# Kernel optimization log

Hardware: AMD Instinct MI355X
Metric: run time of the kernel (lower is better)

## Reference

```python
"""Bidirectional hybrid encoder trunk: 2 layers of Hymba-style parallel head groups.

Each layer: x <- x + W_out( concat_g[ silu(z_g) * mixer_g(RMSNorm(x) W_in) ] ), followed by a
final RMSNorm. The single combined input projection W_in is partitioned among four
head groups (256 channels each):
  A  Conformer convolution module (GLU -> depthwise conv width 31 -> LayerNorm -> swish)
  B  short gated convolution  B * conv3(C * x)
  C  sliding-window grouped-query attention (+-128 tokens), rotary, per-head sink logit
  D  2-D neighbourhood attention on a (ROWS x 64) token grid with learned 2-D relative bias
Inputs:  x (BATCH, SEQ, D_MODEL) float32 plus per-layer parameters stacked on a leading DEPTH axis.
Output:  (BATCH, SEQ, D_MODEL).
"""
import jax, jax.numpy as jnp
from jax import lax
import numpy as np

D_MODEL = 1024
BATCH = 4
SEQ = 4096
DEPTH = 2

GRID_W = 64
D_GROUP = 256
N_GROUPS = 4
D_MIX = N_GROUPS * D_GROUP
HEAD_DIM = 64
CONV_A_WIDTH = 31
CONV_B_WIDTH = 3
SWA_Q_HEADS = D_GROUP // HEAD_DIM
SWA_KV_HEADS = 2
SWA_WINDOW = 128
SWA_BLOCK = 128
NA_HEADS = D_GROUP // HEAD_DIM
NA_KH_MAX = 8
NA_KW = 16
ROPE_THETA = 10000.0
EPS = 1e-6
NEG_INF = -1e30

SPLIT_SIZES = (
    D_GROUP, D_GROUP, D_GROUP,
    D_GROUP, D_GROUP, D_GROUP, D_GROUP,
    SWA_Q_HEADS * HEAD_DIM, SWA_KV_HEADS * HEAD_DIM,
    SWA_KV_HEADS * HEAD_DIM, D_GROUP,
    NA_HEADS * HEAD_DIM, NA_HEADS * HEAD_DIM,
    NA_HEADS * HEAD_DIM, D_GROUP,
)
D_IN = sum(SPLIT_SIZES)


def rmsnorm(x, g):
    x32 = x.astype(jnp.float32)
    y = x32 * lax.rsqrt(jnp.mean(x32 * x32, axis=-1, keepdims=True) + EPS)
    return y.astype(x.dtype) * g


def layernorm(x, g, b):
    x32 = x.astype(jnp.float32)
    mu = jnp.mean(x32, axis=-1, keepdims=True)
    xc = x32 - mu
    y = xc * lax.rsqrt(jnp.mean(xc * xc, axis=-1, keepdims=True) + EPS)
    return y.astype(x.dtype) * g + b


def depthwise_conv(x, w):
    """Centred depthwise conv over positions. x (B, S, C), w (width, C)."""
    width, ch = w.shape
    pad = (width - 1) // 2
    return lax.conv_general_dilated(
        x, w[:, None, :], window_strides=(1,), padding=[(pad, pad)],
        dimension_numbers=("NWC", "WIO", "NWC"), feature_group_count=ch)


def rope(x, pos):
    """Rotary (rotate-half form, full head dim). x (B, S, H, D), pos (S,) float32."""
    d = x.shape[-1]
    inv_freq = ROPE_THETA ** (-jnp.arange(0, d, 2, dtype=jnp.float32) / d)
    ang = pos[:, None] * inv_freq[None, :]
    cos = jnp.cos(ang)[None, :, None, :].astype(x.dtype)
    sin = jnp.sin(ang)[None, :, None, :].astype(x.dtype)
    x1, x2 = x[..., : d // 2], x[..., d // 2:]
    return jnp.concatenate([x1 * cos - x2 * sin, x2 * cos + x1 * sin], axis=-1)


def conformer_conv(u, v, conv_w, conv_b, ln_g, ln_b):
    """Conformer conv module up to the final pointwise projection (held by W_out)."""
    h = u * jax.nn.sigmoid(v)
    h = depthwise_conv(h, conv_w) + conv_b
    h = layernorm(h, ln_g, ln_b)
    return jax.nn.silu(h)


def short_gated_conv(bg, cg, xv, conv_w):
    """B * conv_w3(C * x), centred width-3 depthwise conv."""
    return bg * depthwise_conv(cg * xv, conv_w)


def window_gqa(q, k, v, sink):
    """Bidirectional sliding-window GQA with sink logit, banded 128-query blocks.
    q (B, S, Hq, D); k, v (B, S, Hkv, D); sink (Hq,). Returns (B, S, Hq*D)."""
    b, s, hq, d = q.shape
    hkv = k.shape[2]
    g = hq // hkv
    nb = s // SWA_BLOCK
    pos = jnp.arange(s, dtype=jnp.float32)
    q = rope(q, pos)
    k = rope(k, pos)
    qb = q.reshape(b, nb, SWA_BLOCK, hkv, g, d)
    pad = ((0, 0), (SWA_BLOCK, SWA_BLOCK), (0, 0), (0, 0))
    kp = jnp.pad(k, pad).reshape(b, nb + 2, SWA_BLOCK, hkv, d)
    vp = jnp.pad(v, pad).reshape(b, nb + 2, SWA_BLOCK, hkv, d)
    kw = jnp.concatenate([kp[:, :-2], kp[:, 1:-1], kp[:, 2:]], axis=2)
    vw = jnp.concatenate([vp[:, :-2], vp[:, 1:-1], vp[:, 2:]], axis=2)
    scores = jnp.einsum("bnqhgd,bnkhd->bnhgqk", qb, kw).astype(jnp.float32) * (d ** -0.5)
    blk = jnp.arange(nb)[:, None, None]
    qpos = blk * SWA_BLOCK + jnp.arange(SWA_BLOCK)[None, :, None]
    kpos = (blk - 1) * SWA_BLOCK + jnp.arange(3 * SWA_BLOCK)[None, None, :]
    valid = (jnp.abs(kpos - qpos) <= SWA_WINDOW) & (kpos >= 0) & (kpos < s)
    scores = jnp.where(valid[None, :, None, None], scores, NEG_INF)
    sink_col = jnp.broadcast_to(sink.astype(jnp.float32).reshape(1, 1, hkv, g, 1, 1),
                                scores.shape[:-1] + (1,))
    p = jax.nn.softmax(jnp.concatenate([scores, sink_col], axis=-1), axis=-1)[..., :-1]
    o = jnp.einsum("bnhgqk,bnkhd->bnqhgd", p.astype(v.dtype), vw)
    return o.reshape(b, s, hq * d)


def neighborhood_attn(q, k, v, rpb):
    """2-D neighbourhood attention over the (ROWS x GRID_W) grid, clamped windows of
    min(8, ROWS) x 16 keys, learned per-head 2-D relative bias.
    q, k, v (B, S, H, D); rpb (H, 2*NA_KH_MAX-1, 2*NA_KW-1). Returns (B, S, H*D)."""
    b, s, h, d = q.shape
    rows = s // GRID_W
    kh = min(NA_KH_MAX, rows)
    r = jnp.arange(rows)
    r0 = jnp.clip(r - kh // 2, 0, rows - kh)
    row_idx = r0[:, None] + jnp.arange(kh)[None, :]
    qg = q.reshape(b, rows, GRID_W, h, d)
    kg = jnp.take(k.reshape(b, rows, GRID_W, h, d), row_idx, axis=1)
    vg = jnp.take(v.reshape(b, rows, GRID_W, h, d), row_idx, axis=1)
    scores = jnp.einsum("brqhd,brikhd->brhqik", qg, kg).astype(jnp.float32) * (d ** -0.5)
    c = jnp.arange(GRID_W)
    c0 = jnp.clip(c - NA_KW // 2, 0, GRID_W - NA_KW)
    col_ok = (c[None, :] >= c0[:, None]) & (c[None, :] < c0[:, None] + NA_KW)
    dr = row_idx - r[:, None] + (NA_KH_MAX - 1)
    dc = jnp.clip(c[None, :] - c[:, None], -(NA_KW - 1), NA_KW - 1) + (NA_KW - 1)
    bias = jnp.take(rpb[:, dr], dc, axis=-1)
    bias = bias.transpose(1, 0, 3, 2, 4).astype(jnp.float32)
    scores = jnp.where(col_ok[:, None, :], scores + bias[None], NEG_INF)
    p = jax.nn.softmax(scores.reshape(b, rows, h, GRID_W, kh * GRID_W), axis=-1)
    p = p.reshape(scores.shape).astype(v.dtype)
    o = jnp.einsum("brhqik,brikhd->brqhd", p, vg)
    return o.reshape(b, s, h * d)


def hybrid_layer(x, norm_g, w_in, w_out, conv_a_w, conv_a_b, ln_a_g, ln_a_b,
                 conv_b_w, swa_sink, na_rpb):
    b, s, _ = x.shape
    h = rmsnorm(x, norm_g)
    proj = jnp.einsum("bsd,de->bse", h, w_in)
    split_points = np.cumsum(SPLIT_SIZES)[:-1].tolist()
    (a_u, a_v, a_z,
     b_b, b_c, b_x, b_z,
     c_q, c_k, c_v, c_z,
     d_q, d_k, d_v, d_z) = jnp.split(proj, split_points, axis=-1)
    y_a = conformer_conv(a_u, a_v, conv_a_w, conv_a_b, ln_a_g, ln_a_b) * jax.nn.silu(a_z)
    y_b = short_gated_conv(b_b, b_c, b_x, conv_b_w) * jax.nn.silu(b_z)
    y_c = window_gqa(c_q.reshape(b, s, SWA_Q_HEADS, HEAD_DIM),
                     c_k.reshape(b, s, SWA_KV_HEADS, HEAD_DIM),
                     c_v.reshape(b, s, SWA_KV_HEADS, HEAD_DIM), swa_sink) * jax.nn.silu(c_z)
    y_d = neighborhood_attn(d_q.reshape(b, s, NA_HEADS, HEAD_DIM),
                            d_k.reshape(b, s, NA_HEADS, HEAD_DIM),
                            d_v.reshape(b, s, NA_HEADS, HEAD_DIM), na_rpb) * jax.nn.silu(d_z)
    y = jnp.concatenate([y_a, y_b, y_c, y_d], axis=-1)
    return x + jnp.einsum("bse,ed->bsd", y, w_out)


def setup_inputs(seed: int = 0) -> dict:
    key = jax.random.key(seed)
    ks = jax.random.split(key, 12)
    f32 = jnp.float32
    x = jax.random.normal(ks[0], (BATCH, SEQ, D_MODEL), f32)
    norm_g = 1.0 + 0.05 * jax.random.normal(ks[1], (DEPTH, D_MODEL), f32)
    w_in = jax.random.normal(ks[2], (DEPTH, D_MODEL, D_IN), f32) * D_MODEL ** -0.5
    w_out = jax.random.normal(ks[3], (DEPTH, D_MIX, D_MODEL), f32) * D_MIX ** -0.5
    conv_a_w = jax.random.normal(ks[4], (DEPTH, CONV_A_WIDTH, D_GROUP), f32) * CONV_A_WIDTH ** -0.5
    conv_a_b = 0.02 * jax.random.normal(ks[5], (DEPTH, D_GROUP), f32)
    ln_a_g = 1.0 + 0.05 * jax.random.normal(ks[6], (DEPTH, D_GROUP), f32)
    ln_a_b = 0.02 * jax.random.normal(ks[7], (DEPTH, D_GROUP), f32)
    conv_b_w = jax.random.normal(ks[8], (DEPTH, CONV_B_WIDTH, D_GROUP), f32) * CONV_B_WIDTH ** -0.5
    swa_sink = jax.random.normal(ks[9], (DEPTH, SWA_Q_HEADS), f32)
    na_rpb = 0.1 * jax.random.normal(ks[10], (DEPTH, NA_HEADS, 2 * NA_KH_MAX - 1, 2 * NA_KW - 1), f32)
    final_norm_g = 1.0 + 0.05 * jax.random.normal(ks[11], (D_MODEL,), f32)
    return {"x": x, "norm_g": norm_g, "w_in": w_in, "w_out": w_out,
            "conv_a_w": conv_a_w, "conv_a_b": conv_a_b, "ln_a_g": ln_a_g, "ln_a_b": ln_a_b,
            "conv_b_w": conv_b_w, "swa_sink": swa_sink, "na_rpb": na_rpb,
            "final_norm_g": final_norm_g}


def reference(x, norm_g, w_in, w_out, conv_a_w, conv_a_b, ln_a_g, ln_a_b,
              conv_b_w, swa_sink, na_rpb, final_norm_g):
    for l in range(DEPTH):
        x = hybrid_layer(x, norm_g[l], w_in[l], w_out[l], conv_a_w[l], conv_a_b[l],
                         ln_a_g[l], ln_a_b[l], conv_b_w[l], swa_sink[l], na_rpb[l])
    return rmsnorm(x, final_norm_g)
```

## Files before the change

kernel.hip:

```cpp
#include <hip/hip_runtime.h>
#include <cstdio>
#include <cstdint>

#ifndef MK_N_LAUNCHES
#define MK_N_LAUNCHES 1
#endif

namespace pg8 {
#define PG8_LAS __attribute__((address_space(3)))
typedef unsigned short bf16_t;
typedef short bf16x8 __attribute__((ext_vector_type(8)));
typedef float f32x4 __attribute__((ext_vector_type(4)));
typedef unsigned u32x4 __attribute__((ext_vector_type(4)));
constexpr int BM = 256, BK = 64, HALF = 128, HTB = HALF * BK * 2  , STAGE_BYTES = 8 * HTB, NXCD = 8, WGM = 8;

__host__ __device__ __forceinline__ int lds_byte(int r, int c) { const int st = (r >> 4) * 2 + (c >> 5), rr = r & 15, cc = c & 31, ob = rr * 64 + cc * 2; return st * 1024 + (ob ^ (((ob >> 9) & 1) << 5)); }
__host__ __device__ __forceinline__ void stage_rc(int b, int& R, int& C) { const int st = b / 1024, sb = b % 1024, swz = sb ^ (((sb >> 9) & 1) << 5); R = (st >> 1) * 16 + swz / 64; C = (st & 1) * 32 + (swz % 64) / 2; }
__host__ __device__ __forceinline__ int perm32(int rho) { const int n = rho >> 4, i = rho & 15; return 8 * (i >> 2) + 4 * n + (i & 3); }

struct Unit { int pm, pn; };
struct Gemm { const bf16_t* A; const bf16_t* Bt; int M, N, K; };

struct StaticOrder {
    int nM, nN, nwg, G, c;
// ... 357 lines not shown
            for (int ai = 0; ai < 2; ++ai)
#pragma unroll
                for (int m = 0; m < 4; ++m) {
                    f32x4 o[2];
#pragma unroll
                    for (int n = 0; n < 2; ++n) { const f32x4 a = acc[ai][0][m][n] * rs[ai][m], b = acc[ai][1][m][n] * rs[ai][m];
#pragma unroll
                        for (int i = 0; i < 4; ++i) o[n][i] = pn < 2 ? a[i] * sigmoidf_(b[i]) : pn < 4 ? a[i] * b[i] : a[i] * siluf_(b[i]); }
                    *(v4u*)(O + (size_t)(row0 + ai * 128 + m * 16) * 256) = pack8(o[0], o[1]);
                }
        } else if (pn == 7) {
            bf16* O = IB + (size_t)IB_CQ * IB_ELEMS + 64 * wc + 8 * fq;
#pragma unroll
            for (int ai = 0; ai < 2; ++ai)
#pragma unroll
                for (int m = 0; m < 4; ++m) { const int row = row0 + ai * 128 + m * 16; const f32x4* rp = (const f32x4*)(rope + (size_t)(row & (SEQ - 1)) * 32 + 8 * fq);
                    f32x4 o1[2], o2[2];
#pragma unroll
                    for (int n = 0; n < 2; ++n) { const f32x4 cs0 = rp[2 * n], cs1 = rp[2 * n + 1]; const f32x4 x1 = acc[ai][0][m][n] * (QSCALE * rs[ai][m]), x2 = acc[ai][1][m][n] * (QSCALE * rs[ai][m]);
                        o1[n][0] = x1[0] * cs0[0] - x2[0] * cs0[1]; o2[n][0] = x2[0] * cs0[0] + x1[0] * cs0[1];
                        o1[n][1] = x1[1] * cs0[2] - x2[1] * cs0[3]; o2[n][1] = x2[1] * cs0[2] + x1[1] * cs0[3];
                        o1[n][2] = x1[2] * cs1[0] - x2[2] * cs1[1]; o2[n][2] = x2[2] * cs1[0] + x1[2] * cs1[1];
                        o1[n][3] = x1[3] * cs1[2] - x2[3] * cs1[3]; o2[n][3] = x2[3] * cs1[2] + x1[3] * cs1[3]; }
                    *(v4u*)(O + (size_t)row * 256) = pack8(o1[0], o1[1]); *(v4u*)(O + (size_t)row * 256 + 32) = pack8(o2[0], o2[1]);
                    asm volatile("" ::: "memory"); }
        } else if (pn == 8) {
            if (wc < 2) {
                bf16* O = IB + (size_t)IB_CKV * IB_ELEMS + 64 * wc + 8 * fq;
#pragma unroll
                for (int ai = 0; ai < 2; ++ai)
#pragma unroll
                    for (int m = 0; m < 4; ++m) { const int row = row0 + ai * 128 + m * 16; const f32x4* rp = (const f32x4*)(rope + (size_t)(row & (SEQ - 1)) * 32 + 8 * fq);
                        f32x4 o1[2], o2[2];
#pragma unroll
                        for (int n = 0; n < 2; ++n) { const f32x4 cs0 = rp[2 * n], cs1 = rp[2 * n + 1]; const f32x4 x1 = acc[ai][0][m][n] * rs[ai][m], x2 = acc[ai][1][m][n] * rs[ai][m];
                            o1[n][0] = x1[0] * cs0[0] - x2[0] * cs0[1]; o2[n][0] = x2[0] * cs0[0] + x1[0] * cs0[1];
                            o1[n][1] = x1[1] * cs0[2] - x2[1] * cs0[3]; o2[n][1] = x2[1] * cs0[2] + x1[1] * cs0[3];
                            o1[n][2] = x1[2] * cs1[0] - x2[2] * cs1[1]; o2[n][2] = x2[2] * cs1[0] + x1[2] * cs1[1];
                            o1[n][3] = x1[3] * cs1[2] - x2[3] * cs1[3]; o2[n][3] = x2[3] * cs1[2] + x1[3] * cs1[3]; }
                        *(v4u*)(O + (size_t)row * 256) = pack8(o1[0], o1[1]); *(v4u*)(O + (size_t)row * 256 + 32) = pack8(o2[0], o2[1]);
                        asm volatile("" ::: "memory"); }
            } else {
                bf16* O = IB + (size_t)IB_CKV * IB_ELEMS + 128 + 32 * (wc - 2) + 8 * fq;
#pragma unroll
                for (int ai = 0; ai < 2; ++ai)
#pragma unroll
                    for (int m = 0; m < 4; ++m) { const int row = row0 + ai * 128 + m * 16;
#pragma unroll
                        for (int bj = 0; bj < 2; ++bj) *(v4u*)(O + (size_t)row * 256 + 64 * bj) = pack8(acc[ai][bj][m][0] * rs[ai][m], acc[ai][bj][m][1] * rs[ai][m]); }
            }
        } else {
            const int ib = pn == 6 ? IB_AZ : pn == 9 ? IB_CZ : pn == 10 ? IB_DQ : pn == 11 ? IB_DK : pn == 12 ? IB_DV : IB_DZ;
            const int mode = (pn == 6 || pn == 9 || pn == 13) ? 1 : (pn == 10 ? 2 : 0);
            bf16* O = IB + (size_t)ib * IB_ELEMS + cl;
#pragma unroll
            for (int ai = 0; ai < 2; ++ai)
#pragma unroll
                for (int m = 0; m < 4; ++m) { const int row = row0 + ai * 128 + m * 16;
#pragma unroll
                    for (int bj = 0; bj < 2; ++bj) { f32x4 v[2];
#pragma unroll
                        for (int n = 0; n < 2; ++n) { v[n] = acc[ai][bj][m][n] * rs[ai][m];
                            if (mode == 1) {
#pragma unroll
                                for (int i = 0; i < 4; ++i) v[n][i] = siluf_(v[n][i]); }
                            else if (mode == 2) v[n] = v[n] * QSCALE; }
                        *(v4u*)(O + (size_t)row * 256 + 128 * bj) = pack8(v[0], v[1]); } }
        }
    }
};
struct EpiOutProj {
    static constexpr bool PERM = true, AFTER_DRAIN = true;
    const float* base; float* out; bf16* xn; float* ssqp;
    __device__ __forceinline__ void fused(f32x4 (&acc)[2][2][4][2], const pg8::Unit& u, int wr, int wc, int fr, int fq, LAS unsigned char* lds, int wid, int lane) const {
        const int row0 = u.pm * 256 + wr * 64 + fr, col0 = u.pn * 256 + wc * 32 + 8 * fq;
        LAS float* P = (LAS float*)lds;
#pragma unroll
        for (int ai = 0; ai < 2; ++ai)
#pragma unroll
            for (int m = 0; m < 4; ++m) { const size_t off = (size_t)(row0 + ai * 128 + m * 16) * D + col0; float q = 0.f;
#pragma unroll
                for (int bj = 0; bj < 2; ++bj) { const f32x4 v0 = *(const f32x4*)(base + off + bj * 128) + acc[ai][bj][m][0], v1 = *(const f32x4*)(base + off + bj * 128 + 4) + acc[ai][bj][m][1];
                    *(f32x4*)(out + off + bj * 128) = v0; *(f32x4*)(out + off + bj * 128 + 4) = v1;
                    q += ((v0[0] * v0[0] + v0[1] * v0[1]) + (v0[2] * v0[2] + v0[3] * v0[3])) + ((v1[0] * v1[0] + v1[1] * v1[1]) + (v1[2] * v1[2] + v1[3] * v1[3]));
                    if (xn) *(v4u*)(xn + off + bj * 128) = EpiInProj::pack8(v0, v1); }
                q += __shfl_xor(q, 16); q += __shfl_xor(q, 32);
                if (fq == 0) P[(ai * 128 + wr * 64 + m * 16 + fr) * 4 + wc] = q;
                if (m & 1) asm volatile("" ::: "memory"); }
        asm volatile("s_waitcnt lgkmcnt(0)" ::: "memory"); __builtin_amdgcn_s_barrier(); asm volatile("" ::: "memory");
        const int t = wid * 64 + lane;
        if (t < 256) { const f32x4 p = *(const LAS f32x4*)(P + 4 * t); ssqp[(size_t)u.pn * M + u.pm * 256 + t] = (p[0] + p[1]) + (p[2] + p[3]); }
    }
};

__device__ __forceinline__ void mixer_a(Frame& F, int layer) {
    LAS unsigned char* lds = F.lds;
    const bf16* H = F.IB + (size_t)IB_H * IB_ELEMS; const bf16* AZ = F.IB + (size_t)IB_AZ * IB_ELEMS;
    const float* cw = F.conv_a_w + layer * 31 * 256; const float* cb = F.conv_a_b + layer * 256; const float* lg = F.ln_a_g + layer * 256; const float* lb = F.ln_a_b + layer * 256;
    const int tid_ = opaque_tid(), lane_ = tid_ & 63, wave_ = __builtin_amdgcn_readfirstlane(tid_ >> 6);
    const int cp = tid_ & 127, tq = tid_ >> 7;
    for (int u = F.vcu; u < M / 64; u += F.G) {
        const int t0 = u * 64, s0 = t0 & (SEQ - 1), bbase = t0 - s0;
        for (int c = tid_; c < 94 * 32; c += 512) { const int i = c >> 5, ch = c & 31, s = s0 - 15 + i; v4u v = (v4u){0u, 0u, 0u, 0u};
            if (s >= 0 && s < SEQ) v = *(const GAS v4u*)(H + (size_t)(bbase + s) * 256 + ch * 8);
            *(LAS v4u*)(lds + i * 512 + ch * 16) = v; }
        __syncthreads();
        {
            float w0[31], w1[31];
#pragma unroll
            for (int j = 0; j < 31; ++j) { const f32x2 w = *(const GAS f32x2*)(cw + j * 256 + 2 * cp); w0[j] = w.x; w1[j] = w.y; }
            const f32x2 bb = *(const GAS f32x2*)(cb + 2 * cp);
            float a0[16], a1[16];
#pragma unroll
            for (int o = 0; o < 16; ++o) { a0[o] = bb.x; a1[o] = bb.y; }
#pragma unroll
            for (int i = 0; i < 46; ++i) { const unsigned hv = *(const LAS unsigned*)(lds + (tq * 16 + i) * 512 + cp * 4); const float h0 = bflo(hv), h1 = bfhi(hv);
#pragma unroll
                for (int o = 0; o < 16; ++o) { const int j = i - o; if (j >= 0 && j <= 30) { a0[o] += w0[j] * h0; a1[o] += w1[j] * h1; } } }
#pragma unroll
            for (int o = 0; o < 16; ++o) *(LAS f32x2*)(lds + 49152 + ((tq * 16 + o) * 256 + 2 * cp) * 4) = (f32x2){a0[o], a1[o]};
        }
        __syncthreads();
        {
            const f32x4 g4 = *(const GAS f32x4*)(lg + 4 * lane_), b4 = *(const GAS f32x4*)(lb + 4 * lane_);
#pragma unroll 2
            for (int k = 0; k < 8; ++k) { const int tok = 8 * wave_ + k; const f32x4 xv = *(const LAS f32x4*)(lds + 49152 + (tok * 256 + 4 * lane_) * 4);
                const float mean = wave_sum((xv.x + xv.y) + (xv.z + xv.w)) * (1.f / 256.f); const f32x4 d = xv - mean;
                const float var = wave_sum((d.x * d.x + d.y * d.y) + (d.z * d.z + d.w * d.w)) * (1.f / 256.f); const float rstd = 1.0f / sqrtf(var + EPS);
                const f32x4 y = d * rstd * g4 + b4;
                const v2u az = *(const GAS v2u*)(AZ + (size_t)(t0 + tok) * 256 + 4 * lane_);
                v2u o; o.x = pk2(siluf_(y.x) * bflo(az.x), siluf_(y.y) * bfhi(az.x)); o.y = pk2(siluf_(y.z) * bflo(az.y), siluf_(y.w) * bfhi(az.y));
                *(GAS v2u*)(F.Y + (size_t)(t0 + tok) * D + 4 * lane_) = o; }
        }
        __syncthreads();
    }
}
__device__ __forceinline__ void mixer_b(Frame& F, int layer) {
    const bf16* CX = F.IB + (size_t)IB_CX * IB_ELEMS; const bf16* GB = F.IB + (size_t)IB_GB * IB_ELEMS; const float* w = F.conv_b_w + layer * 3 * 256;
    const int tid_ = opaque_tid();
    for (int it = F.vcu * 512 + tid_; it < M * 32; it += F.G * 512) { const int t = it >> 5, ch = (it & 31) * 8, s = t & (SEQ - 1);
        const v4u z = (v4u){0u, 0u, 0u, 0u};
        const v4u xm = s > 0 ? *(const GAS v4u*)(CX + (size_t)(t - 1) * 256 + ch) : z, x0 = *(const GAS v4u*)(CX + (size_t)t * 256 + ch), xp = s < SEQ - 1 ? *(const GAS v4u*)(CX + (size_t)(t + 1) * 256 + ch) : z;
        const v4u gb = *(const GAS v4u*)(GB + (size_t)t * 256 + ch);
        v4u o;
#pragma unroll
        for (int q = 0; q < 4; ++q) { const int c0 = ch + 2 * q;
            const float r0 = w[c0] * bflo(xm[q]) + w[256 + c0] * bflo(x0[q]) + w[512 + c0] * bflo(xp[q]);
            const float r1 = w[c0 + 1] * bfhi(xm[q]) + w[256 + c0 + 1] * bfhi(x0[q]) + w[512 + c0 + 1] * bfhi(xp[q]);
            o[q] = pk2(bflo(gb[q]) * r0, bfhi(gb[q]) * r1); }
        *(GAS v4u*)(F.Y + (size_t)t * D + 256 + ch) = o; }
}
typedef short v4i16_t __attribute__((ext_vector_type(4)));
constexpr int ATT_PITCH = 144;
struct AttnState { float m, l; f32x4 o[4]; };
__device__ __forceinline__ bf16x8 vtr2(const LAS unsigned char* p) {
    const v4i16_t lo = __builtin_amdgcn_ds_read_tr16_b64_v4i16((LAS v4i16_t*)p), hi = __builtin_amdgcn_ds_read_tr16_b64_v4i16((LAS v4i16_t*)(p + 16 * ATT_PITCH));
    return (bf16x8){lo[0], lo[1], lo[2], lo[3], hi[0], hi[1], hi[2], hi[3]};
}
__device__ __forceinline__ void attn_step(AttnState& st, f32x4 s0, f32x4 s1, const bf16x8 (&vf)[4]) {
    float mx = fmaxf(fmaxf(fmaxf(s0[0], s0[1]), fmaxf(s0[2], s0[3])), fmaxf(fmaxf(s1[0], s1[1]), fmaxf(s1[2], s1[3])));
    mx = fmaxf(mx, __shfl_xor(mx, 16)); mx = fmaxf(mx, __shfl_xor(mx, 32));
    if (__any(mx > st.m)) { const float mn = fmaxf(st.m, mx), a = __builtin_amdgcn_exp2f(st.m - mn); st.l *= a;
#pragma unroll
        for (int dt = 0; dt < 4; ++dt) st.o[dt] = st.o[dt] * a;
        st.m = mn; }
    f32x4 p0, p1;
#pragma unroll
    for (int r = 0; r < 4; ++r) { p0[r] = __builtin_amdgcn_exp2f(s0[r] - st.m); p1[r] = __builtin_amdgcn_exp2f(s1[r] - st.m); }
    st.l += ((p0[0] + p0[1]) + (p0[2] + p0[3])) + ((p1[0] + p1[1]) + (p1[2] + p1[3]));
    v4u pw; pw.x = pg8::cvt_pk_bf16(p0[0], p0[1]); pw.y = pg8::cvt_pk_bf16(p0[2], p0[3]); pw.z = pg8::cvt_pk_bf16(p1[0], p1[1]); pw.w = pg8::cvt_pk_bf16(p1[2], p1[3]);
    const bf16x8 pf = __builtin_bit_cast(bf16x8, pw);
#pragma unroll
    for (int dt = 0; dt < 4; ++dt) st.o[dt] = __builtin_amdgcn_mfma_f32_16x16x32_bf16(vf[dt], pf, st.o[dt], 0, 0, 0);
}
__device__ __forceinline__ void attn_finish(const AttnState& st, const bf16* gate_row, bf16* out_row, int g) {
    float l = st.l; l += __shfl_xor(l, 16); l += __shfl_xor(l, 32); const float inv = 1.0f / l;
#pragma unroll
    for (int dt = 0; dt < 4; ++dt) { const v2u gz = *(const GAS v2u*)(gate_row + 16 * dt + 4 * g); const f32x4 o = st.o[dt] * inv;
        v2u w; w.x = pk2(o[0] * bflo(gz.x), o[1] * bfhi(gz.x)); w.y = pk2(o[2] * bflo(gz.y), o[3] * bfhi(gz.y));
        *(GAS v2u*)(out_row + 16 * dt + 4 * g) = w; }
}
__device__ __forceinline__ void mixer_c(Frame& F, int layer) {
    const bf16* CQ = F.IB + (size_t)IB_CQ * IB_ELEMS; const bf16* CKV = F.IB + (size_t)IB_CKV * IB_ELEMS; const bf16* CZ = F.IB + (size_t)IB_CZ * IB_ELEMS;
    const int tid_ = opaque_tid(), lane = tid_ & 63, wave_ = __builtin_amdgcn_readfirstlane(tid_ >> 6), g = lane >> 4, li = lane & 15;
    LAS unsigned char* Kl = F.lds; LAS unsigned char* Vl = F.lds + 384 * ATT_PITCH;
    for (int u = F.vcu; u < NB * 32 * 2; u += F.G) {
        const int kvh = u & 1, n = (u >> 1) & 31, b = u >> 6;
        const int tq0 = b * SEQ + n * 128, tk0 = tq0 - 128, kk_lo = n == 0 ? 128 : 0, kk_hi = n == 31 ? 255 : 383;
        __syncthreads();
#pragma unroll
        for (int it = 0; it < 6; ++it) { const int c = tid_ + 512 * it, row = c >> 3, ch = c & 7;
            if (row >= kk_lo && row <= kk_hi) { const bf16* src = CKV + (size_t)(tk0 + row) * 256 + 64 * kvh + 8 * ch;
                const v4u kv = *(const GAS v4u*)src, vv = *(const GAS v4u*)(src + 128);
                *(LAS v4u*)(Kl + row * ATT_PITCH + ch * 16) = kv; *(LAS v4u*)(Vl + row * ATT_PITCH + ch * 16) = vv; } }
        __syncthreads();
        const int hq = 2 * kvh + (wave_ >> 2), wq = wave_ & 3;
        bf16x8 qf[2][2];
#pragma unroll
        for (int qt = 0; qt < 2; ++qt)
#pragma unroll
            for (int ks = 0; ks < 2; ++ks) qf[qt][ks] = *(const GAS bf16x8*)(CQ + (size_t)(tq0 + 32 * wq + 16 * qt + li) * 256 + 64 * hq + 32 * ks + 8 * g);
        const float sink = F.swa_sink[layer * 4 + hq] * LOG2E;
        AttnState st[2];
#pragma unroll
        for (int qt = 0; qt < 2; ++qt) { st[qt].m = sink; st[qt].l = g == 0 ? 1.0f : 0.0f;
#pragma unroll
            for (int dt = 0; dt < 4; ++dt) st[qt].o[dt] = (f32x4){0.f, 0.f, 0.f, 0.f}; }
#pragma unroll 1
        for (int s = 0; s < 9; ++s) { const int kb = 32 * wq + 32 * s; if (kb < kk_lo || kb > kk_hi) continue;
            bf16x8 kf[2][2], vf[4];
#pragma unroll
            for (int kt = 0; kt < 2; ++kt)
#pragma unroll
                for (int ks = 0; ks < 2; ++ks) kf[kt][ks] = *(const LAS bf16x8*)(Kl + (kb + 16 * kt + li) * ATT_PITCH + (32 * ks + 8 * g) * 2);
#pragma unroll
            for (int dt = 0; dt < 4; ++dt) vf[dt] = vtr2(Vl + (kb + 4 * g + (li >> 2)) * ATT_PITCH + (16 * dt + 4 * (li & 3)) * 2);
#pragma unroll
            for (int qt = 0; qt < 2; ++qt) { const f32x4 z = (f32x4){0.f, 0.f, 0.f, 0.f};
                f32x4 s0 = __builtin_amdgcn_mfma_f32_16x16x32_bf16(kf[0][0], qf[qt][0], z, 0, 0, 0); s0 = __builtin_amdgcn_mfma_f32_16x16x32_bf16(kf[0][1], qf[qt][1], s0, 0, 0, 0);
                f32x4 s1 = __builtin_amdgcn_mfma_f32_16x16x32_bf16(kf[1][0], qf[qt][0], z, 0, 0, 0); s1 = __builtin_amdgcn_mfma_f32_16x16x32_bf16(kf[1][1], qf[qt][1], s1, 0, 0, 0);
                if (s == 0 || s == 8) { const int qrel = 16 * qt + li;
#pragma unroll
                    for (int r = 0; r < 4; ++r) { const int k0 = 4 * g + r, k1 = 16 + 4 * g + r;
                        const bool v0 = s == 0 ? k0 >= qrel : k0 <= qrel, v1 = s == 0 ? k1 >= qrel : k1 <= qrel;
                        s0[r] = v0 ? s0[r] : -INFINITY; s1[r] = v1 ? s1[r] : -INFINITY; } }
                attn_step(st[qt], s0, s1, vf); }
        }
#pragma unroll
        for (int qt = 0; qt < 2; ++qt) { const size_t tok = (size_t)(tq0 + 32 * wq + 16 * qt + li);
            attn_finish(st[qt], CZ + tok * 256 + 64 * hq, F.Y + tok * D + 512 + 64 * hq, g); }
    }
}
constexpr int NA_BIAS_OFF = 9 * 64 * ATT_PITCH;
__device__ __forceinline__ void mixer_d(Frame& F, int layer) {
    const bf16* DQ = F.IB + (size_t)IB_DQ * IB_ELEMS; const bf16* DK = F.IB + (size_t)IB_DK * IB_ELEMS; const bf16* DV = F.IB + (size_t)IB_DV * IB_ELEMS; const bf16* DZ = F.IB + (size_t)IB_DZ * IB_ELEMS;
    const int tid_ = opaque_tid(), lane = tid_ & 63, wave_ = __builtin_amdgcn_readfirstlane(tid_ >> 6), g = lane >> 4, li = lane & 15;
    LAS unsigned char* Vl = F.lds; LAS float* bias = (LAS float*)(F.lds + NA_BIAS_OFF);
    for (int u = F.vcu; u < NB * 4 * 32; u += F.G) {
        const int rp = u & 31, h = (u >> 5) & 3, b = u >> 7, ra = 2 * rp;
        const int r0a = ra - 4 < 0 ? 0 : (ra - 4 > 56 ? 56 : ra - 4), r0b = ra - 3 < 0 ? 0 : (ra - 3 > 56 ? 56 : ra - 3), nrows = r0b + 8 - r0a;
        const size_t tb = (size_t)b * SEQ;
        __syncthreads();
        for (int c = tid_; c < nrows * 64 * 8; c += 512) { const int row = c >> 3, ch = c & 7;
            *(LAS v4u*)(Vl + row * ATT_PITCH + ch * 16) = *(const GAS v4u*)(DV + (tb + r0a * 64 + row) * 256 + 64 * h + 8 * ch); }
        for (int c = tid_; c < 544; c += 512) { const int e = c - 32; bias[c] = (e >= 0 && e < 465) ? F.na_rpb[(size_t)(layer * 4 + h) * 465 + e] * LOG2E : 0.f; }
        __syncthreads();
        const int rr = wave_ >> 2, qg = wave_ & 3, r = ra + rr, r0 = rr ? r0b : r0a, wc0 = qg == 0 ? 0 : qg == 1 ? 8 : qg == 2 ? 24 : 32;
        const int c = 16 * qg + li, c0 = c - 8 < 0 ? 0 : (c - 8 > 48 ? 48 : c - 8), lo = c0 - wc0;
        const size_t tokq = tb + r * 64 + c;
        bf16x8 qf[2];
#pragma unroll
        for (int ks = 0; ks < 2; ++ks) qf[ks] = *(const GAS bf16x8*)(DQ + tokq * 256 + 64 * h + 32 * ks + 8 * g);
        AttnState st; st.m = -1e30f; st.l = 0.f;
#pragma unroll
        for (int dt = 0; dt < 4; ++dt) st.o[dt] = (f32x4){0.f, 0.f, 0.f, 0.f};
        const bf16* kbase = DK + (tb + wc0 + li) * 256 + 64 * h + 8 * g;
        bf16x8 kf[2][2];
#pragma unroll
        for (int kt = 0; kt < 2; ++kt)
#pragma unroll
            for (int ks = 0; ks < 2; ++ks) kf[kt][ks] = *(const GAS bf16x8*)(kbase + (size_t)(r0 * 64 + 16 * kt) * 256 + 32 * ks);
#pragma unroll 1
        for (int ki = 0; ki < 8; ++ki) { const int kr = r0 + ki, krn = ki < 7 ? kr + 1 : kr;
            bf16x8 kn[2][2], vf[4];
#pragma unroll
            for (int kt = 0; kt < 2; ++kt)
#pragma unroll
                for (int ks = 0; ks < 2; ++ks) kn[kt][ks] = *(const GAS bf16x8*)(kbase + (size_t)(krn * 64 + 16 * kt) * 256 + 32 * ks);
#pragma unroll
            for (int dt = 0; dt < 4; ++dt) vf[dt] = vtr2(Vl + ((kr - r0a) * 64 + wc0 + 4 * g + (li >> 2)) * ATT_PITCH + (16 * dt + 4 * (li & 3)) * 2);
            const f32x4 z = (f32x4){0.f, 0.f, 0.f, 0.f};
            f32x4 s0 = __builtin_amdgcn_mfma_f32_16x16x32_bf16(kf[0][0], qf[0], z, 0, 0, 0); s0 = __builtin_amdgcn_mfma_f32_16x16x32_bf16(kf[0][1], qf[1], s0, 0, 0, 0);
            f32x4 s1 = __builtin_amdgcn_mfma_f32_16x16x32_bf16(kf[1][0], qf[0], z, 0, 0, 0); s1 = __builtin_amdgcn_mfma_f32_16x16x32_bf16(kf[1][1], qf[1], s1, 0, 0, 0);
            const LAS float* brow = bias + 32 + (kr - r + 7) * 31 + (wc0 - c + 15);
#pragma unroll
            for (int q = 0; q < 4; ++q) { const int k0 = 4 * g + q, k1 = 16 + 4 * g + q;
                const float b0 = brow[k0], b1 = brow[k1];
                s0[q] = (k0 >= lo && k0 <= lo + 15) ? s0[q] + b0 : -INFINITY; s1[q] = (k1 >= lo && k1 <= lo + 15) ? s1[q] + b1 : -INFINITY; }
            attn_step(st, s0, s1, vf);
#pragma unroll
            for (int kt = 0; kt < 2; ++kt)
#pragma unroll
                for (int ks = 0; ks < 2; ++ks) kf[kt][ks] = kn[kt][ks];
        }
        attn_finish(st, DZ + tokq * 256 + 64 * h, F.Y + tokq * D + 768 + 64 * h, g);
    }
}

struct Args { const float* in[12]; float* out; unsigned char* ws; int ph_lo, ph_hi, li, pad; };
__global__ void __launch_bounds__(NWAVES * 64, 2) hymba_fwd(Args args) {
    extern __shared__ __attribute__((aligned(16))) unsigned char lds[];
    Frame F;
    F.lds = (LAS unsigned char*)lds;
    F.MISC = (volatile LAS unsigned*)(F.lds + MISC_OFF);
    F.tid = threadIdx.x; F.lane = F.tid & 63; F.wave = __builtin_amdgcn_readfirstlane(F.tid >> 6);
    F.G = gridDim.x; { const int bx = blockIdx.x; F.vcu = (F.G % 8 == 0) ? (bx % 8) * (F.G / 8) + bx / 8 : bx; }
    unsigned char* ws = args.ws;
    F.ctl = (gu32*)(ws + WS_CTL);
    F.x = args.in[0]; F.norm_g = args.in[1]; F.w_in = args.in[2]; F.w_out = args.in[3]; F.conv_a_w = args.in[4]; F.conv_a_b = args.in[5]; F.ln_a_g = args.in[6]; F.ln_a_b = args.in[7];
    F.conv_b_w = args.in[8]; F.swa_sink = args.in[9]; F.na_rpb = args.in[10]; F.final_g = args.in[11]; F.out = args.out;
    F.Win_t = (bf16*)(ws + WS_WIN); F.Wout_t = (bf16*)(ws + WS_WOUT); F.XN = (bf16*)(ws + WS_XN); F.Y = (bf16*)(ws + WS_Y); F.IB = (bf16*)(ws + WS_I); F.rope = (f32x2*)(ws + WS_ROPE); F.ssqp = (float*)(ws + WS_SSQ);
    for (int u = F.tid; u < (LDS_BYTES - LDSCTL_OFF) / 4; u += NWAVES * 64) ((LAS unsigned*)(F.lds + LDSCTL_OFF))[u] = 0u;
    __syncthreads();
    XcdBarrier bar; bar.bar = (unsigned*)(F.ctl + CW_BAR); bar.x = 0; bar.st = nullptr;
    if (N_LAUNCHES == 1) bar = xcd_barrier_post((unsigned*)(F.ctl + CW_BAR), F.MISC + 8);
#define GRID_BAR() do { if (N_LAUNCHES == 1) xcd_barrier(bar); } while (0)
    const int lo = args.ph_lo, hi = args.ph_hi;
#define IN(k) (lo <= (k) && (k) < hi)
#define BOTH(k) (IN(k) && IN((k) + 1))

    if (IN(0)) { p0_prologue(F); if (BOTH(0)) GRID_BAR(); }
#pragma unroll 1
    for (int l = 0; l < DEPTH; ++l) {
        const int pb = 1 + 4 * l;
        if (IN(pb)) {
            pg8::Gemm g{F.XN, F.Win_t + (size_t)l * NIN * D, M, NIN, D}; pg8::StaticOrder S; S.init(M, NIN, F.G, (int)blockIdx.x);
            EpiInProj E{F.IB, F.rope, F.ssqp};
            pg8::gemm_phase<EpiInProj, pg8::StaticOrder, true, true>(F.lds + RING_OFF, g, S, E);
            if (BOTH(pb)) GRID_BAR();
        }
        if (IN(pb + 1)) {
            mixer_a(F, l); mixer_b(F, l); mixer_c(F, l); mixer_d(F, l);
            if (BOTH(pb + 1)) GRID_BAR();
        }
        if (IN(pb + 2)) {
            pg8::Gemm g{F.Y, F.Wout_t + (size_t)l * D * D, M, D, D}; pg8::StaticOrder S; S.init(M, D, F.G, (int)blockIdx.x);
            EpiOutProj E{l == 0 ? F.x : F.out, F.out, l + 1 < DEPTH ? F.XN : nullptr, F.ssqp};
            pg8::gemm_phase<EpiOutProj, pg8::StaticOrder, false, true>(F.lds + RING_OFF, g, S, E);
            if (BOTH(pb + 2)) GRID_BAR();
        }
        if (IN(pb + 3) && l + 1 == DEPTH) {
            const int tid_ = opaque_tid(), lane_ = tid_ & 63, wave_ = __builtin_amdgcn_readfirstlane(tid_ >> 6);
            const int gw = F.vcu * NWAVES + wave_, NGW = F.G * NWAVES;
            for (int m = gw; m < M; m += NGW) rms_row_final(lane_, F.out + (size_t)m * D, F.out + (size_t)m * D, F.final_g, F.ssqp, m);
        }
    }
#undef IN
#undef BOTH
}

extern "C" void kernel_launch(void* const* d_in, const int* in_sizes, int n_in, void* d_out, int out_size, void* d_ws, size_t ws_size, hipStream_t stream) {
    static int grid = 0;
    if (grid == 0) {
        if (n_in != 12 || in_sizes[0] != M * D || out_size != M * D || ws_size < WS_END) { fprintf(stderr, "kernel_launch: unexpected shapes (n_in %d, in0 %d, out %d, ws %zu); nothing launched\n", n_in, n_in > 0 ? in_sizes[0] : -1, out_size, ws_size); grid = -1; return; }
        int dev = 0, cus = 0, per_cu = 0;
        if (hipGetDevice(&dev) != hipSuccess || hipDeviceGetAttribute(&cus, hipDeviceAttributeMultiprocessorCount, dev) != hipSuccess) { grid = -1; return; }
        if (hipFuncSetAttribute((const void*)hymba_fwd, hipFuncAttributeMaxDynamicSharedMemorySize, LDS_BYTES) != hipSuccess) { fprintf(stderr, "kernel_launch: hipFuncSetAttribute failed\n"); grid = -1; return; }
        if (hipOccupancyMaxActiveBlocksPerMultiprocessor(&per_cu, (const void*)hymba_fwd, NWAVES * 64, LDS_BYTES) != hipSuccess || per_cu < 1)
            fprintf(stderr, "kernel_launch: note: occupancy query reports %d workgroups per CU\n", per_cu);
        (void)hipGetLastError();
        grid = cus;
    }
    if (grid < 0) return;
    if (hipMemsetAsync((char*)d_ws + WS_CTL, 0, CTL_ZERO_BYTES, stream) != hipSuccess) return;
    Args a{};
    for (int i = 0; i < 12; ++i) a.in[i] = (const float*)d_in[i];
    a.out = (float*)d_out; a.ws = (unsigned char*)d_ws;
    if (N_LAUNCHES == 1) {
        a.ph_lo = 0; a.ph_hi = N_PHASES; a.li = 0;
        hipLaunchKernelGGL(hymba_fwd, dim3(grid), dim3(NWAVES * 64), LDS_BYTES, stream, a);
    } else {
        for (int li = 0; li < N_PHASES; ++li) { a.ph_lo = li; a.ph_hi = li + 1; a.li = li;
            hipLaunchKernelGGL(hymba_fwd, dim3(grid), dim3(NWAVES * 64), LDS_BYTES, stream, a); }
    }
}
```

Before: 601.1 us.

## Lazy softmax rescale, fold max into MFMA accumulator, and share K across two NA rows

The online softmax now subtracts the running max by seeding the QK^T MFMA accumulator with -m, and rescales only when some score exceeds a threshold (ATT_THR = 8 in log2 units), which removes most per-step shuffles and rescales. Neighbourhood attention now handles two query rows per wave, so each K fragment load and V LDS tile serves both rows, with software-pipelined K register double buffering and a fully unrolled schedule. The SWA barrier is moved past the Q loads to overlap them with the KV staging. This raises register pressure and the LDS footprint (the bias offset is moved from 9 to 11 rows), and the threshold trick lets unnormalised exponents grow up to 2^8 before rescaling.

```diff
diff --git a/kernel.hip b/kernel.hip
--- a/kernel.hip
+++ b/kernel.hip
@@ -533,21 +533,31 @@
 }
 typedef short v4i16_t __attribute__((ext_vector_type(4)));
 constexpr int ATT_PITCH = 144;
-struct AttnState { float m, l; f32x4 o[4]; };
+struct AttnState { float m, l; f32x4 negm; f32x4 o[4]; };
+constexpr float ATT_THR = 8.0f;
 __device__ __forceinline__ bf16x8 vtr2(const LAS unsigned char* p) {
     const v4i16_t lo = __builtin_amdgcn_ds_read_tr16_b64_v4i16((LAS v4i16_t*)p), hi = __builtin_amdgcn_ds_read_tr16_b64_v4i16((LAS v4i16_t*)(p + 16 * ATT_PITCH));
     return (bf16x8){lo[0], lo[1], lo[2], lo[3], hi[0], hi[1], hi[2], hi[3]};
 }
+__device__ __forceinline__ void attn_init(AttnState& st, float m0, float l0) {
+    st.m = m0; st.l = l0; st.negm = (f32x4){-m0, -m0, -m0, -m0};
+#pragma unroll
+    for (int dt = 0; dt < 4; ++dt) st.o[dt] = (f32x4){0.f, 0.f, 0.f, 0.f};
+}
+template <bool FIRST>
 __device__ __forceinline__ void attn_step(AttnState& st, f32x4 s0, f32x4 s1, const bf16x8 (&vf)[4]) {
     float mx = fmaxf(fmaxf(fmaxf(s0[0], s0[1]), fmaxf(s0[2], s0[3])), fmaxf(fmaxf(s1[0], s1[1]), fmaxf(s1[2], s1[3])));
-    mx = fmaxf(mx, __shfl_xor(mx, 16)); mx = fmaxf(mx, __shfl_xor(mx, 32));
-    if (__any(mx > st.m)) { const float mn = fmaxf(st.m, mx), a = __builtin_amdgcn_exp2f(st.m - mn); st.l *= a;
-#pragma unroll
-        for (int dt = 0; dt < 4; ++dt) st.o[dt] = st.o[dt] * a;
-        st.m = mn; }
+    if (FIRST || __any(mx > ATT_THR)) {
+        mx = fmaxf(mx, __shfl_xor(mx, 16)); mx = fmaxf(mx, __shfl_xor(mx, 32));
+        const float d = FIRST ? mx : fmaxf(mx, 0.f);
+        if (!FIRST) { const float a = __builtin_amdgcn_exp2f(-d); st.l *= a;
+#pragma unroll
+            for (int dt = 0; dt < 4; ++dt) st.o[dt] = st.o[dt] * a; }
+        st.m += d; st.negm = (f32x4){-st.m, -st.m, -st.m, -st.m}; s0 = s0 - d; s1 = s1 - d;
+    }
     f32x4 p0, p1;
 #pragma unroll
-    for (int r = 0; r < 4; ++r) { p0[r] = __builtin_amdgcn_exp2f(s0[r] - st.m); p1[r] = __builtin_amdgcn_exp2f(s1[r] - st.m); }
+    for (int r = 0; r < 4; ++r) { p0[r] = __builtin_amdgcn_exp2f(s0[r]); p1[r] = __builtin_amdgcn_exp2f(s1[r]); }
     st.l += ((p0[0] + p0[1]) + (p0[2] + p0[3])) + ((p1[0] + p1[1]) + (p1[2] + p1[3]));
     v4u pw; pw.x = pg8::cvt_pk_bf16(p0[0], p0[1]); pw.y = pg8::cvt_pk_bf16(p0[2], p0[3]); pw.z = pg8::cvt_pk_bf16(p1[0], p1[1]); pw.w = pg8::cvt_pk_bf16(p1[2], p1[3]);
     const bf16x8 pf = __builtin_bit_cast(bf16x8, pw);
@@ -561,6 +571,7 @@
         v2u w; w.x = pk2(o[0] * bflo(gz.x), o[1] * bfhi(gz.x)); w.y = pk2(o[2] * bflo(gz.y), o[3] * bfhi(gz.y));
         *(GAS v2u*)(out_row + 16 * dt + 4 * g) = w; }
 }
+#define MFMA16(a, b, c) __builtin_amdgcn_mfma_f32_16x16x32_bf16(a, b, c, 0, 0, 0)
 __device__ __forceinline__ void mixer_c(Frame& F, int layer) {
     const bf16* CQ = F.IB + (size_t)IB_CQ * IB_ELEMS; const bf16* CKV = F.IB + (size_t)IB_CKV * IB_ELEMS; const bf16* CZ = F.IB + (size_t)IB_CZ * IB_ELEMS;
     const int tid_ = opaque_tid(), lane = tid_ & 63, wave_ = __builtin_amdgcn_readfirstlane(tid_ >> 6), g = lane >> 4, li = lane & 15;
@@ -574,7 +585,6 @@
             if (row >= kk_lo && row <= kk_hi) { const bf16* src = CKV + (size_t)(tk0 + row) * 256 + 64 * kvh + 8 * ch;
                 const v4u kv = *(const GAS v4u*)src, vv = *(const GAS v4u*)(src + 128);
                 *(LAS v4u*)(Kl + row * ATT_PITCH + ch * 16) = kv; *(LAS v4u*)(Vl + row * ATT_PITCH + ch * 16) = vv; } }
-        __syncthreads();
         const int hq = 2 * kvh + (wave_ >> 2), wq = wave_ & 3;
         bf16x8 qf[2][2];
 #pragma unroll
@@ -583,10 +593,8 @@
             for (int ks = 0; ks < 2; ++ks) qf[qt][ks] = *(const GAS bf16x8*)(CQ + (size_t)(tq0 + 32 * wq + 16 * qt + li) * 256 + 64 * hq + 32 * ks + 8 * g);
         const float sink = F.swa_sink[layer * 4 + hq] * LOG2E;
         AttnState st[2];
-#pragma unroll
-        for (int qt = 0; qt < 2; ++qt) { st[qt].m = sink; st[qt].l = g == 0 ? 1.0f : 0.0f;
-#pragma unroll
-            for (int dt = 0; dt < 4; ++dt) st[qt].o[dt] = (f32x4){0.f, 0.f, 0.f, 0.f}; }
+        attn_init(st[0], sink, g == 0 ? 1.0f : 0.0f); attn_init(st[1], sink, g == 0 ? 1.0f : 0.0f);
+        __syncthreads();
 #pragma unroll 1
         for (int s = 0; s < 9; ++s) { const int kb = 32 * wq + 32 * s; if (kb < kk_lo || kb > kk_hi) continue;
             bf16x8 kf[2][2], vf[4];
@@ -597,74 +605,94 @@
 #pragma unroll
             for (int dt = 0; dt < 4; ++dt) vf[dt] = vtr2(Vl + (kb + 4 * g + (li >> 2)) * ATT_PITCH + (16 * dt + 4 * (li & 3)) * 2);
 #pragma unroll
-            for (int qt = 0; qt < 2; ++qt) { const f32x4 z = (f32x4){0.f, 0.f, 0.f, 0.f};
-                f32x4 s0 = __builtin_amdgcn_mfma_f32_16x16x32_bf16(kf[0][0], qf[qt][0], z, 0, 0, 0); s0 = __builtin_amdgcn_mfma_f32_16x16x32_bf16(kf[0][1], qf[qt][1], s0, 0, 0, 0);
-                f32x4 s1 = __builtin_amdgcn_mfma_f32_16x16x32_bf16(kf[1][0], qf[qt][0], z, 0, 0, 0); s1 = __builtin_amdgcn_mfma_f32_16x16x32_bf16(kf[1][1], qf[qt][1], s1, 0, 0, 0);
+            for (int qt = 0; qt < 2; ++qt) {
+                f32x4 s0 = MFMA16(kf[0][0], qf[qt][0], st[qt].negm); s0 = MFMA16(kf[0][1], qf[qt][1], s0);
+                f32x4 s1 = MFMA16(kf[1][0], qf[qt][0], st[qt].negm); s1 = MFMA16(kf[1][1], qf[qt][1], s1);
                 if (s == 0 || s == 8) { const int qrel = 16 * qt + li;
 #pragma unroll
                     for (int r = 0; r < 4; ++r) { const int k0 = 4 * g + r, k1 = 16 + 4 * g + r;
                         const bool v0 = s == 0 ? k0 >= qrel : k0 <= qrel, v1 = s == 0 ? k1 >= qrel : k1 <= qrel;
                         s0[r] = v0 ? s0[r] : -INFINITY; s1[r] = v1 ? s1[r] : -INFINITY; } }
-                attn_step(st[qt], s0, s1, vf); }
+                attn_step<false>(st[qt], s0, s1, vf); }
         }
 #pragma unroll
         for (int qt = 0; qt < 2; ++qt) { const size_t tok = (size_t)(tq0 + 32 * wq + 16 * qt + li);
             attn_finish(st[qt], CZ + tok * 256 + 64 * hq, F.Y + tok * D + 512 + 64 * hq, g); }
     }
 }
-constexpr int NA_BIAS_OFF = 9 * 64 * ATT_PITCH;
+constexpr int NA_BIAS_OFF = 11 * 64 * ATT_PITCH;
+template <bool F0, bool F1, bool A0, bool A1>
+__device__ __forceinline__ void na_step(AttnState& st0, AttnState& st1, const bf16x8 (&kf)[2][2], const bf16x8 (&qf)[2][2], const bf16x8 (&vf)[4], const LAS float* brow0, const LAS float* brow1, int g, int lo) {
+    float bz0[4], bz1[4], by0[4], by1[4];
+#pragma unroll
+    for (int q = 0; q < 4; ++q) { if (A0) { bz0[q] = brow0[4 * g + q]; bz1[q] = brow0[16 + 4 * g + q]; } if (A1) { by0[q] = brow1[4 * g + q]; by1[q] = brow1[16 + 4 * g + q]; } }
+    if (A0) { f32x4 s0 = MFMA16(kf[0][0], qf[0][0], st0.negm); s0 = MFMA16(kf[0][1], qf[0][1], s0); f32x4 s1 = MFMA16(kf[1][0], qf[0][0], st0.negm); s1 = MFMA16(kf[1][1], qf[0][1], s1);
+#pragma unroll
+        for (int q = 0; q < 4; ++q) { const int k0 = 4 * g + q, k1 = 16 + 4 * g + q;
+            s0[q] = (k0 >= lo && k0 <= lo + 15) ? s0[q] + bz0[q] : -INFINITY; s1[q] = (k1 >= lo && k1 <= lo + 15) ? s1[q] + bz1[q] : -INFINITY; }
+        attn_step<F0>(st0, s0, s1, vf); }
+    if (A1) { f32x4 s0 = MFMA16(kf[0][0], qf[1][0], st1.negm); s0 = MFMA16(kf[0][1], qf[1][1], s0); f32x4 s1 = MFMA16(kf[1][0], qf[1][0], st1.negm); s1 = MFMA16(kf[1][1], qf[1][1], s1);
+#pragma unroll
+        for (int q = 0; q < 4; ++q) { const int k0 = 4 * g + q, k1 = 16 + 4 * g + q;
+            s0[q] = (k0 >= lo && k0 <= lo + 15) ? s0[q] + by0[q] : -INFINITY; s1[q] = (k1 >= lo && k1 <= lo + 15) ? s1[q] + by1[q] : -INFINITY; }
+        attn_step<F1>(st1, s0, s1, vf); }
+}
 __device__ __forceinline__ void mixer_d(Frame& F, int layer) {
     const bf16* DQ = F.IB + (size_t)IB_DQ * IB_ELEMS; const bf16* DK = F.IB + (size_t)IB_DK * IB_ELEMS; const bf16* DV = F.IB + (size_t)IB_DV * IB_ELEMS; const bf16* DZ = F.IB + (size_t)IB_DZ * IB_ELEMS;
     const int tid_ = opaque_tid(), lane = tid_ & 63, wave_ = __builtin_amdgcn_readfirstlane(tid_ >> 6), g = lane >> 4, li = lane & 15;
     LAS unsigned char* Vl = F.lds; LAS float* bias = (LAS float*)(F.lds + NA_BIAS_OFF);
-    for (int u = F.vcu; u < NB * 4 * 32; u += F.G) {
-        const int rp = u & 31, h = (u >> 5) & 3, b = u >> 7, ra = 2 * rp;
-        const int r0a = ra - 4 < 0 ? 0 : (ra - 4 > 56 ? 56 : ra - 4), r0b = ra - 3 < 0 ? 0 : (ra - 3 > 56 ? 56 : ra - 3), nrows = r0b + 8 - r0a;
+    for (int u = F.vcu; u < NB * 4 * 16; u += F.G) {
+        const int rq = u & 15, h = (u >> 4) & 3, b = u >> 6, ra = 4 * rq;
+        const int lo_row = ra - 4 < 0 ? 0 : (ra - 4 > 56 ? 56 : ra - 4), hi_r0 = ra - 1 > 56 ? 56 : ra - 1  ;
+        const int hi_row = (hi_r0 < 0 ? 0 : hi_r0) + 7, nrows = hi_row - lo_row + 1;
         const size_t tb = (size_t)b * SEQ;
         __syncthreads();
         for (int c = tid_; c < nrows * 64 * 8; c += 512) { const int row = c >> 3, ch = c & 7;
-            *(LAS v4u*)(Vl + row * ATT_PITCH + ch * 16) = *(const GAS v4u*)(DV + (tb + r0a * 64 + row) * 256 + 64 * h + 8 * ch); }
+            *(LAS v4u*)(Vl + row * ATT_PITCH + ch * 16) = *(const GAS v4u*)(DV + (tb + lo_row * 64 + row) * 256 + 64 * h + 8 * ch); }
         for (int c = tid_; c < 544; c += 512) { const int e = c - 32; bias[c] = (e >= 0 && e < 465) ? F.na_rpb[(size_t)(layer * 4 + h) * 465 + e] * LOG2E : 0.f; }
+        const int rpw = wave_ >> 2, qg = wave_ & 3, rA = ra + 2 * rpw, rB = rA + 1;
+        const int r0A = rA - 4 < 0 ? 0 : (rA - 4 > 56 ? 56 : rA - 4), r0B = rB - 4 < 0 ? 0 : (rB - 4 > 56 ? 56 : rB - 4), dB = r0B - r0A;
+        const int wc0 = qg == 0 ? 0 : qg == 1 ? 8 : qg == 2 ? 24 : 32;
+        const int c = 16 * qg + li, c0 = c - 8 < 0 ? 0 : (c - 8 > 48 ? 48 : c - 8), lo = c0 - wc0;
+        const size_t tokA = tb + rA * 64 + c, tokB = tokA + 64;
+        bf16x8 qf[2][2];
+#pragma unroll
+        for (int ks = 0; ks < 2; ++ks) { qf[0][ks] = *(const GAS bf16x8*)(DQ + tokA * 256 + 64 * h + 32 * ks + 8 * g); qf[1][ks] = *(const GAS bf16x8*)(DQ + tokB * 256 + 64 * h + 32 * ks + 8 * g); }
+        AttnState stA, stB; attn_init(stA, 0.f, 0.f); attn_init(stB, 0.f, 0.f);
+        const bf16* kbase = DK + (tb + wc0 + li) * 256 + 64 * h + 8 * g;
+        bf16x8 kfr[2][2][2];
+#define NA_KLOAD(slot, j) do { const int kr_ = (r0A + (j)) > 63 ? 63 : (r0A + (j)); _Pragma("unroll") for (int kt = 0; kt < 2; ++kt) _Pragma("unroll") for (int ks = 0; ks < 2; ++ks) \
+            kfr[slot][kt][ks] = *(const GAS bf16x8*)(kbase + (size_t)(kr_ * 64 + 16 * kt) * 256 + 32 * ks); } while (0)
+        NA_KLOAD(0, 0); NA_KLOAD(1, 1);
         __syncthreads();
-        const int rr = wave_ >> 2, qg = wave_ & 3, r = ra + rr, r0 = rr ? r0b : r0a, wc0 = qg == 0 ? 0 : qg == 1 ? 8 : qg == 2 ? 24 : 32;
-        const int c = 16 * qg + li, c0 = c - 8 < 0 ? 0 : (c - 8 > 48 ? 48 : c - 8), lo = c0 - wc0;
-        const size_t tokq = tb + r * 64 + c;
-        bf16x8 qf[2];
-#pragma unroll
-        for (int ks = 0; ks < 2; ++ks) qf[ks] = *(const GAS bf16x8*)(DQ + tokq * 256 + 64 * h + 32 * ks + 8 * g);
-        AttnState st; st.m = -1e30f; st.l = 0.f;
-#pragma unroll
-        for (int dt = 0; dt < 4; ++dt) st.o[dt] = (f32x4){0.f, 0.f, 0.f, 0.f};
-        const bf16* kbase = DK + (tb + wc0 + li) * 256 + 64 * h + 8 * g;
-        bf16x8 kf[2][2];
-#pragma unroll
-        for (int kt = 0; kt < 2; ++kt)
-#pragma unroll
-            for (int ks = 0; ks < 2; ++ks) kf[kt][ks] = *(const GAS bf16x8*)(kbase + (size_t)(r0 * 64 + 16 * kt) * 256 + 32 * ks);
-#pragma unroll 1
-        for (int ki = 0; ki < 8; ++ki) { const int kr = r0 + ki, krn = ki < 7 ? kr + 1 : kr;
-            bf16x8 kn[2][2], vf[4];
-#pragma unroll
-            for (int kt = 0; kt < 2; ++kt)
-#pragma unroll
-                for (int ks = 0; ks < 2; ++ks) kn[kt][ks] = *(const GAS bf16x8*)(kbase + (size_t)(krn * 64 + 16 * kt) * 256 + 32 * ks);
-#pragma unroll
-            for (int dt = 0; dt < 4; ++dt) vf[dt] = vtr2(Vl + ((kr - r0a) * 64 + wc0 + 4 * g + (li >> 2)) * ATT_PITCH + (16 * dt + 4 * (li & 3)) * 2);
-            const f32x4 z = (f32x4){0.f, 0.f, 0.f, 0.f};
-            f32x4 s0 = __builtin_amdgcn_mfma_f32_16x16x32_bf16(kf[0][0], qf[0], z, 0, 0, 0); s0 = __builtin_amdgcn_mfma_f32_16x16x32_bf16(kf[0][1], qf[1], s0, 0, 0, 0);
-            f32x4 s1 = __builtin_amdgcn_mfma_f32_16x16x32_bf16(kf[1][0], qf[0], z, 0, 0, 0); s1 = __builtin_amdgcn_mfma_f32_16x16x32_bf16(kf[1][1], qf[1], s1, 0, 0, 0);
-            const LAS float* brow = bias + 32 + (kr - r + 7) * 31 + (wc0 - c + 15);
-#pragma unroll
-            for (int q = 0; q < 4; ++q) { const int k0 = 4 * g + q, k1 = 16 + 4 * g + q;
-                const float b0 = brow[k0], b1 = brow[k1];
-                s0[q] = (k0 >= lo && k0 <= lo + 15) ? s0[q] + b0 : -INFINITY; s1[q] = (k1 >= lo && k1 <= lo + 15) ? s1[q] + b1 : -INFINITY; }
-            attn_step(st, s0, s1, vf);
-#pragma unroll
-            for (int kt = 0; kt < 2; ++kt)
-#pragma unroll
-                for (int ks = 0; ks < 2; ++ks) kf[kt][ks] = kn[kt][ks];
-        }
-        attn_finish(st, DZ + tokq * 256 + 64 * h, F.Y + tokq * D + 768 + 64 * h, g);
+        const LAS float* bcol = bias + 32 + (wc0 - c + 15);
+        const LAS unsigned char* vbase = Vl + ((r0A - lo_row) * 64 + wc0 + 4 * g + (li >> 2)) * ATT_PITCH + (4 * (li & 3)) * 2;
+#define NA_STEP(j, F0, F1, A0, A1) do { bf16x8 vf[4]; _Pragma("unroll") for (int dt = 0; dt < 4; ++dt) vf[dt] = vtr2(vbase + (j) * 64 * ATT_PITCH + 32 * dt); \
+            na_step<F0, F1, A0, A1>(stA, stB, kfr[(j) & 1], qf, vf, bcol + (r0A + (j) - rA + 7) * 31, bcol + (r0A + (j) - rB + 7) * 31, g, lo); } while (0)
+        if (dB == 0) {
+            NA_STEP(0, true, true, true, true);   NA_KLOAD(0, 2);
+            NA_STEP(1, false, false, true, true); NA_KLOAD(1, 3);
+            NA_STEP(2, false, false, true, true); NA_KLOAD(0, 4);
+            NA_STEP(3, false, false, true, true); NA_KLOAD(1, 5);
+            NA_STEP(4, false, false, true, true); NA_KLOAD(0, 6);
+            NA_STEP(5, false, false, true, true); NA_KLOAD(1, 7);
+            NA_STEP(6, false, false, true, true);
+            NA_STEP(7, false, false, true, true);
+        } else {
+            NA_STEP(0, true, false, true, false); NA_KLOAD(0, 2);
+            NA_STEP(1, false, true, true, true);  NA_KLOAD(1, 3);
+            NA_STEP(2, false, false, true, true); NA_KLOAD(0, 4);
+            NA_STEP(3, false, false, true, true); NA_KLOAD(1, 5);
+            NA_STEP(4, false, false, true, true); NA_KLOAD(0, 6);
+            NA_STEP(5, false, false, true, true); NA_KLOAD(1, 7);
+            NA_STEP(6, false, false, true, true); NA_KLOAD(0, 8);
+            NA_STEP(7, false, false, true, true);
+            NA_STEP(8, false, false, false, true);
+        }
+#undef NA_STEP
+#undef NA_KLOAD
+        attn_finish(stA, DZ + tokA * 256 + 64 * h, F.Y + tokA * D + 768 + 64 * h, g);
+        attn_finish(stB, DZ + tokB * 256 + 64 * h, F.Y + tokB * D + 768 + 64 * h, g);
     }
 }
 
```

Measured after the change: 575.3 us. -4.3%, faster.
